# Performance work log

Measured on AMD Instinct MI355X. Metric: run time of the kernel, lower is better.

The kernel has to match this reference:

```python
import jax, jax.numpy as jnp
from jax import lax
import numpy as np

D_MODEL = 1024
BATCH = 1
SEQ = 16384
DEPTH = 4
DEC_BATCH = 32
DEC_SEQ = 16
PAST_LEN = 4096

CHUNK = 64
N_META = 16
Q_BLOCK = 128
EPS = 1e-6
F32 = jnp.float32

MLA_HEADS = 8
QK_NOPE = 64
QK_ROPE = 32
V_HEAD = 64
Q_LORA = 384
KV_LORA = 256
ROPE_THETA = 10000.0
MLA_SCALE = (QK_NOPE + QK_ROPE) ** -0.5
MLA_WIDTH = MLA_HEADS * V_HEAD

GDN_HEADS = 4
GDN_DK = 128
GDN_DV = 128
CONV_W = 4
GDN_WIDTH = GDN_HEADS * GDN_DV
GDN_QKV = GDN_HEADS * (2 * GDN_DK + GDN_DV)

MIX_WIDTH = MLA_WIDTH + GDN_WIDTH
D_FF = -(-8 * D_MODEL // (3 * 256)) * 256

OFF_KV = Q_LORA
OFF_PE = OFF_KV + KV_LORA
OFF_QKV = OFF_PE + QK_ROPE
OFF_Z = OFF_QKV + GDN_QKV
OFF_B = OFF_Z + GDN_WIDTH
OFF_A = OFF_B + GDN_HEADS
IN_WIDTH = OFF_A + GDN_HEADS
IN_OFFSETS = (OFF_KV, OFF_PE, OFF_QKV, OFF_Z, OFF_B, OFF_A)


def rmsnorm(x, w):
    xf = x.astype(F32)
    y = xf * lax.rsqrt(jnp.mean(xf * xf, axis=-1, keepdims=True) + EPS)
    return (y * w.astype(F32)).astype(x.dtype)


def l2norm(x):
    xf = x.astype(F32)
    return xf * lax.rsqrt(jnp.sum(xf * xf, axis=-1, keepdims=True) + EPS)


def rope(x, pos):
    half = QK_ROPE // 2
    inv = ROPE_THETA ** (-jnp.arange(half, dtype=F32) / half)
    ang = pos[:, None] * inv[None, :]
    c = jnp.cos(ang)[None, :, None, :]
    s = jnp.sin(ang)[None, :, None, :]
    xf = x.astype(F32)
    x1, x2 = xf[..., :half], xf[..., half:]
    return jnp.concatenate([x1 * c - x2 * s, x1 * s + x2 * c], axis=-1).astype(x.dtype)


def causal_conv(xpad, w):
    L = xpad.shape[1] - (CONV_W - 1)
    y = xpad[:, 0:L] * w[0]
    for i in range(1, CONV_W):
        y = y + xpad[:, i:i + L] * w[i]
    return jax.nn.silu(y)


def mixer_front(x, pre_w, w_in_l, q_norm_l, kv_norm_l, w_uq_l):
    B, L, _ = x.shape
    xn = rmsnorm(x, pre_w)
    c_q, c_kv, k_rope, qkv, z, b, a = jnp.split(xn @ w_in_l, IN_OFFSETS, axis=-1)
    q = (rmsnorm(c_q, q_norm_l) @ w_uq_l).reshape(B, L, MLA_HEADS, QK_NOPE + QK_ROPE)
    return q, rmsnorm(c_kv, kv_norm_l), k_rope, qkv, z, b, a


def mla_prompt(q, c_kv, k_rope, w_uk_l, w_uv_l, pos, cid):
    B, L = q.shape[:2]
    q_pe = rope(q[..., QK_NOPE:], pos)
    k_pe = rope(k_rope[:, :, None, :], pos)
    k_nope = jnp.einsum('blc,chd->blhd', c_kv, w_uk_l)
    v = jnp.einsum('blc,chd->blhd', c_kv, w_uv_l)
    qf = jnp.concatenate([q[..., :QK_NOPE], q_pe], axis=-1)
    kf = jnp.concatenate([k_nope, jnp.broadcast_to(k_pe, (B, L, MLA_HEADS, QK_ROPE))], axis=-1)
    s_m = jnp.einsum('bqhd,bkhd->bhqk', qf[:, :N_META], kf[:, :N_META]).astype(F32) * MLA_SCALE
    o_m = jnp.einsum('bhqk,bkhd->bqhd', jax.nn.softmax(s_m, axis=-1).astype(v.dtype), v[:, :N_META])
    nq = (L - N_META) // Q_BLOCK
    qb = qf[:, N_META:].reshape(B, nq, Q_BLOCK, MLA_HEADS, QK_NOPE + QK_ROPE).transpose(1, 0, 2, 3, 4)
    qcid = cid[N_META:].reshape(nq, Q_BLOCK)

    def attend(args):
        qblk, qc = args
        s = jnp.einsum('bqhd,bkhd->bhqk', qblk, kf).astype(F32) * MLA_SCALE
        s = jnp.where((cid[None, :] <= qc[:, None])[None, None], s, -jnp.inf)
        p = jax.nn.softmax(s, axis=-1).astype(v.dtype)
        return jnp.einsum('bhqk,bkhd->bqhd', p, v)

    o_f = lax.map(attend, (qb, qcid))
    o_f = o_f.transpose(1, 0, 2, 3, 4).reshape(B, L - N_META, MLA_HEADS, V_HEAD)
    return jnp.concatenate([o_m, o_f], axis=1), k_pe[:, :, 0]


def mla_sample(q, c_kv, k_rope, cache_lat, cache_pe, w_uk_l, w_uv_l, pos):
    q_pe = rope(q[..., QK_NOPE:], pos)
    k_pe = rope(k_rope[:, :, None, :], pos)[:, :, 0]
    cache_lat = cache_lat.astype(c_kv.dtype)
    cache_pe = cache_pe.astype(k_pe.dtype)
    q_lat = jnp.einsum('bthd,chd->bthc', q[..., :QK_NOPE], w_uk_l)
    s_past = jnp.einsum('bthc,bsc->bhts', q_lat, cache_lat) + jnp.einsum('bthr,bsr->bhts', q_pe, cache_pe)
    s_new = jnp.einsum('bthc,bsc->bhts', q_lat, c_kv) + jnp.einsum('bthr,bsr->bhts', q_pe, k_pe)
    s = jnp.concatenate([s_past, s_new], axis=-1).astype(F32) * MLA_SCALE
    p = jax.nn.softmax(s, axis=-1).astype(c_kv.dtype)
    P = cache_lat.shape[1]
    o_lat = jnp.einsum('bhts,bsc->bthc', p[..., :P], cache_lat) + jnp.einsum('bhts,bsc->bthc', p[..., P:], c_kv)
    return jnp.einsum('bthc,chd->bthd', o_lat, w_uv_l), k_pe


def gdn_prepare(u, b, a, a_log_l, dt_bias_l):
    B, L, _ = u.shape
    q, k, v = jnp.split(u.astype(F32), [GDN_HEADS * GDN_DK, 2 * GDN_HEADS * GDN_DK], axis=-1)
    q = l2norm(q.reshape(B, L, GDN_HEADS, GDN_DK)) * (GDN_DK ** -0.5)
    k = l2norm(k.reshape(B, L, GDN_HEADS, GDN_DK))
    v = v.reshape(B, L, GDN_HEADS, GDN_DV)
    beta = jax.nn.sigmoid(b.astype(F32))
    g = -jnp.exp(a_log_l.astype(F32)) * jax.nn.softplus(a.astype(F32) + dt_bias_l.astype(F32))
    return q, k, v, g, beta


def gdn_chunked(q, k, v, g, beta, s0, chunk):
    B, L, H, DK = q.shape
    N = L // chunk
    blk = lambda t: t.reshape((B, N, chunk) + t.shape[2:]).transpose((1, 0, 3, 2) + tuple(range(4, t.ndim + 1)))
    q, k, v, g, beta = blk(q), blk(k), blk(v), blk(g), blk(beta)
    gc = jnp.cumsum(g, axis=-1)
    tri = jnp.tril(jnp.ones((chunk, chunk), bool))
    strict = jnp.tril(jnp.ones((chunk, chunk), bool), k=-1)
    decay = jnp.exp(jnp.where(tri, gc[..., :, None] - gc[..., None, :], -jnp.inf))
    kk = jnp.einsum('nbhid,nbhjd->nbhij', k, k)
    m = jnp.where(strict, beta[..., :, None] * kk * decay, 0.0)
    eye = jnp.eye(chunk, dtype=F32)
    t_mat = lax.linalg.triangular_solve(eye + m, jnp.broadcast_to(eye, m.shape), left_side=True, lower=True)
    u = jnp.einsum('nbhij,nbhjd->nbhid', t_mat, v * beta[..., None])
    w = jnp.einsum('nbhij,nbhjd->nbhid', t_mat, k * (beta * jnp.exp(gc))[..., None])
    qk = jnp.einsum('nbhid,nbhjd->nbhij', q, k) * decay
    qg = q * jnp.exp(gc)[..., None]
    kd = k * jnp.exp(gc[..., -1:] - gc)[..., None]
    glast = jnp.exp(gc[..., -1])

    def step(S, xs):
        u_c, w_c, qk_c, qg_c, kd_c, gl_c = xs
        v_new = u_c - jnp.einsum('bhcd,bhde->bhce', w_c, S)
        o = jnp.einsum('bhcd,bhde->bhce', qg_c, S) + jnp.einsum('bhij,bhje->bhie', qk_c, v_new)
        S = S * gl_c[..., None, None] + jnp.einsum('bhcd,bhce->bhde', kd_c, v_new)
        return S, o

    S, o = lax.scan(step, s0, (u, w, qk, qg, kd, glast))
    o = o.transpose(1, 0, 3, 2, 4).reshape(B, L, H, o.shape[-1])
    return o, S


def gdn_output(o, z, norm_l):
    B, L = o.shape[:2]
    zf = z.astype(F32).reshape(B, L, GDN_HEADS, GDN_DV)
    return (rmsnorm(o, norm_l) * jax.nn.silu(zf)).reshape(B, L, GDN_WIDTH)


def mixer_back(x, o_mla, o_gdn, w_o_l, post_mix_l, pre_ffn_l, w_gate_l, w_up_l, w_down_l, post_ffn_l):
    B, L, _ = x.shape
    mix = jnp.concatenate([o_mla.reshape(B, L, MLA_WIDTH).astype(x.dtype), o_gdn.astype(x.dtype)], axis=-1)
    h = x + rmsnorm(mix @ w_o_l, post_mix_l)
    hn = rmsnorm(h, pre_ffn_l)
    f = (jax.nn.silu(hn @ w_gate_l) * (hn @ w_up_l)) @ w_down_l
    return h + rmsnorm(f, post_ffn_l)


def setup_inputs(seed: int = 0) -> dict:
    key = jax.random.key(seed)
    k = jax.random.split(key, 32)
    nrm = lambda i, shape, scale: jax.random.normal(k[i], shape, F32) * scale
    gain = lambda i, shape: 1.0 + 0.02 * jax.random.normal(k[i], shape, F32)
    dt = jnp.exp(jax.random.uniform(k[14], (DEPTH, GDN_HEADS), F32, np.log(1e-3), np.log(1e-1)))
    return {
        'x_prompt': nrm(0, (BATCH, SEQ, D_MODEL), 1.0),
        'x_sample': nrm(1, (DEC_BATCH, DEC_SEQ, D_MODEL), 1.0),
        'cache_mla_latent': nrm(2, (DEPTH, DEC_BATCH, PAST_LEN, KV_LORA), 1.0),
        'cache_mla_krope': nrm(3, (DEPTH, DEC_BATCH, PAST_LEN, QK_ROPE), 1.0),
        'state_gdn': nrm(4, (DEPTH, DEC_BATCH, GDN_HEADS, GDN_DK, GDN_DV), 0.1),
        'state_gdn_conv': nrm(5, (DEPTH, DEC_BATCH, CONV_W - 1, GDN_QKV), 1.0),
        'meta_tokens': nrm(6, (N_META, D_MODEL), 1.0),
        'pre_mix_norm': gain(7, (DEPTH, D_MODEL)),
        'w_in': nrm(8, (DEPTH, D_MODEL, IN_WIDTH), D_MODEL ** -0.5),
        'q_norm': gain(9, (DEPTH, Q_LORA)),
        'kv_norm': gain(10, (DEPTH, KV_LORA)),
        'w_uq': nrm(11, (DEPTH, Q_LORA, MLA_HEADS * (QK_NOPE + QK_ROPE)), Q_LORA ** -0.5),
        'w_uk': nrm(12, (DEPTH, KV_LORA, MLA_HEADS, QK_NOPE), KV_LORA ** -0.5),
        'w_uv': nrm(13, (DEPTH, KV_LORA, MLA_HEADS, V_HEAD), KV_LORA ** -0.5),
        'conv_w': nrm(15, (DEPTH, CONV_W, GDN_QKV), CONV_W ** -0.5),
        'a_log': jnp.log(jax.random.uniform(k[16], (DEPTH, GDN_HEADS), F32, 1.0, 16.0)),
        'dt_bias': jnp.log(jnp.expm1(dt)),
        'gdn_norm': gain(17, (DEPTH, GDN_DV)),
        'w_o': nrm(18, (DEPTH, MIX_WIDTH, D_MODEL), MIX_WIDTH ** -0.5),
        'post_mix_norm': gain(19, (DEPTH, D_MODEL)),
        'pre_ffn_norm': gain(20, (DEPTH, D_MODEL)),
        'w_gate': nrm(21, (DEPTH, D_MODEL, D_FF), D_MODEL ** -0.5),
        'w_up': nrm(22, (DEPTH, D_MODEL, D_FF), D_MODEL ** -0.5),
        'w_down': nrm(23, (DEPTH, D_FF, D_MODEL), D_FF ** -0.5),
        'post_ffn_norm': gain(24, (DEPTH, D_MODEL)),
    }


def reference(x_prompt, x_sample, cache_mla_latent, cache_mla_krope, state_gdn, state_gdn_conv,
              meta_tokens, pre_mix_norm, w_in, q_norm, kv_norm, w_uq, w_uk, w_uv,
              conv_w, a_log, dt_bias, gdn_norm, w_o, post_mix_norm,
              pre_ffn_norm, w_gate, w_up, w_down, post_ffn_norm):
    B = x_prompt.shape[0]
    T = x_sample.shape[1]
    xp = jnp.concatenate([jnp.broadcast_to(meta_tokens.astype(x_prompt.dtype)[None], (B, N_META, D_MODEL)), x_prompt], axis=1)
    L = xp.shape[1]
    idx = jnp.arange(L)
    cid = jnp.where(idx < N_META, -1, (idx - N_META) // CHUNK)
    pos_p = idx.astype(F32)
    pos_s = (N_META + PAST_LEN + jnp.arange(T)).astype(F32)
    gpad = (-N_META) % CHUNK
# ... rest of the reference not shown
```

## Files before the change

### kernel.hip

```cpp
#include <hip/hip_runtime.h>
#include <hip/hip_cooperative_groups.h>
#include <cstdio>
namespace cg = cooperative_groups;

#ifndef ONE_LAUNCH
#define ONE_LAUNCH 1
#endif
#ifndef PROBE_MASK
#define PROBE_MASK 0
#endif
#ifndef PROBE_FLAGS
#define PROBE_FLAGS 0
#endif

#define DI __device__ __forceinline__
typedef unsigned short ushort_t;
typedef short bf16x8 __attribute__((ext_vector_type(8)));
typedef short s16x4 __attribute__((ext_vector_type(4)));
typedef float f32x16 __attribute__((ext_vector_type(16)));
typedef float f32x2v __attribute__((ext_vector_type(2)));
typedef __bf16 bf16x2v __attribute__((ext_vector_type(2)));
typedef unsigned u32x4 __attribute__((ext_vector_type(4)));
#define MFMA(a, b, c) __builtin_amdgcn_mfma_f32_32x32x16_bf16((a), (b), (c), 0, 0, 0)

constexpr int DM = 1024, LTOK = 16400, DEPTH = 4, DECB = 32, DECT = 16, PAST = 4096;
constexpr int POFF = 48, PEND = 16448, SOFF = 16512, MTOT = 17024;
constexpr int NCH = 257, NITEM = NCH * 4;
constexpr int INP = 2816, DFF = 2816;
constexpr int OFF_KV = 384, OFF_PE = 640, OFF_QKV = 672, OFF_Z = 2208, OFF_B = 2720, OFF_A = 2724, INW = 2728;
constexpr float EPS = 1e-6f;
constexpr float QSCALE = 0.10206207261596577f * 1.4426950408889634f;
constexpr int SMEM_BYTES = 75776 + 16;

constexpr size_t OUT_YP = 0;
constexpr size_t OUT_YS = OUT_YP + (size_t)16384 * 1024;
constexpr size_t OUT_PLAT = OUT_YS + (size_t)512 * 1024;
constexpr size_t OUT_PPE = OUT_PLAT + (size_t)4 * LTOK * 256;
constexpr size_t OUT_PGDN = OUT_PPE + (size_t)4 * LTOK * 32;
constexpr size_t OUT_PCONV = OUT_PGDN + (size_t)4 * 4 * 128 * 128;
constexpr size_t OUT_SLAT = OUT_PCONV + (size_t)4 * 3 * 1536;
constexpr size_t OUT_SPE = OUT_SLAT + (size_t)4 * 32 * 16 * 256;
constexpr size_t OUT_SGDN = OUT_SPE + (size_t)4 * 32 * 16 * 32;
constexpr size_t OUT_SCONV = OUT_SGDN + (size_t)4 * 32 * 4 * 128 * 128;

constexpr size_t al256(size_t x) { return (x + 255) & ~(size_t)255; }
constexpr size_t E_WT_IN = 0;
constexpr size_t E_WT_UQ = E_WT_IN + (size_t)2816 * 1024;
constexpr size_t E_WUQ_BF = E_WT_UQ + (size_t)768 * 384;
constexpr size_t E_WT_UKV = E_WUQ_BF + (size_t)384 * 768;
constexpr size_t E_WUK_BF = E_WT_UKV + (size_t)1024 * 256;
constexpr size_t E_WUV_BF = E_WUK_BF + (size_t)256 * 512;
constexpr size_t E_WABS = E_WUV_BF + (size_t)256 * 512;
constexpr size_t E_WT_O = E_WABS + (size_t)2048 * 384;
constexpr size_t E_WT_OS = E_WT_O + (size_t)1024 * 1024;
constexpr size_t E_WT_GU = E_WT_OS + (size_t)1024 * 2560;
constexpr size_t E_WT_DOWN = E_WT_GU + (size_t)5632 * 1024;
constexpr size_t E_WL = E_WT_DOWN + (size_t)1024 * 2816;

constexpr size_t O_CTR = 0;
constexpr size_t O_BAR = 1024;
constexpr size_t O_W = 16384;
constexpr size_t O_X = al256(O_W + 4 * E_WL * 2);
constexpr size_t O_XN = al256(O_X + (size_t)MTOT * 1024 * 4);
constexpr size_t O_PROJ = al256(O_XN + (size_t)MTOT * 1024 * 2);
constexpr size_t O_CQN = al256(O_PROJ + (size_t)MTOT * INP * 4);
constexpr size_t O_CKV = al256(O_CQN + (size_t)MTOT * 384 * 2);
constexpr size_t O_KPE = al256(O_CKV + (size_t)MTOT * 256 * 2);
constexpr size_t O_QF = al256(O_KPE + (size_t)MTOT * 32 * 2);
constexpr size_t O_QL = al256(O_QF + (size_t)MTOT * 768 * 2);
constexpr size_t O_KF = al256(O_QL + (size_t)512 * 2048 * 2);
constexpr size_t O_VV = al256(O_KF + (size_t)SOFF * 768 * 2);
constexpr size_t O_GQ = al256(O_VV + (size_t)SOFF * 512 * 2);
constexpr size_t O_GK = al256(O_GQ + (size_t)MTOT * 512 * 4);
constexpr size_t O_GV = al256(O_GK + (size_t)MTOT * 512 * 4);
constexpr size_t O_GB = al256(O_GV + (size_t)MTOT * 512 * 4);
constexpr size_t O_GG = al256(O_GB + (size_t)MTOT * 4 * 4);
constexpr size_t O_UT = al256(O_GG + (size_t)MTOT * 4 * 4);
constexpr size_t O_WN = al256(O_UT + (size_t)NITEM * 8192 * 4);
constexpr size_t O_QG = al256(O_WN + (size_t)NITEM * 8192 * 2);
constexpr size_t O_KDT = al256(O_QG + (size_t)NITEM * 8192 * 2);
constexpr size_t O_QKM = al256(O_KDT + (size_t)NITEM * 8192 * 2);
constexpr size_t O_GL = al256(O_QKM + (size_t)NITEM * 4096 * 2);
constexpr size_t O_OG = al256(O_GL + (size_t)NITEM * 4);
constexpr size_t O_MIX = al256(O_OG + (size_t)MTOT * 512 * 4);
constexpr size_t O_MIXS = al256(O_MIX + (size_t)MTOT * 1024 * 2);
constexpr size_t O_PO = al256(O_MIXS + (size_t)512 * 2560 * 2);
constexpr size_t O_PML = al256(O_PO + (size_t)32 * 8 * 128 * 256 * 4);
constexpr size_t O_OMIX = al256(O_PML + (size_t)32 * 8 * 128 * 2 * 4);
constexpr size_t O_ACT = al256(O_OMIX + (size_t)MTOT * 1024 * 4);
constexpr size_t O_X2 = al256(O_ACT + (size_t)MTOT * DFF * 2);
constexpr size_t O_AN = al256(O_X2 + (size_t)MTOT * 1024 * 4);
constexpr size_t O_BN = al256(O_AN + (size_t)NITEM * 16384 * 2);
constexpr size_t O_SPK = al256(O_BN + (size_t)NITEM * 16384 * 4);
constexpr size_t O_END = al256(O_SPK + (size_t)NITEM * 32768);

struct Params {
  const float *x_prompt, *x_sample, *cache_lat, *cache_pe, *state_gdn, *state_conv, *meta, *pre_mix, *w_in, *q_norm,
      *kv_norm, *w_uq, *w_uk, *w_uv, *conv_w, *a_log, *dt_bias, *gdn_norm, *w_o, *post_mix, *pre_ffn, *w_gate, *w_up,
      *w_down, *post_ffn;
  float* out;
  char* ws;
};

DI unsigned pk2(float a, float b) { f32x2v f = {a, b}; bf16x2v r = __builtin_convertvector(f, bf16x2v); return __builtin_bit_cast(unsigned, r); }
DI ushort_t f2bf(float x) { return (ushort_t)(pk2(x, 0.f) & 0xffffu); }
// ... 468 lines not shown
  ushort_t* KDTs = (ushort_t*)(smem + 53248);
  ushort_t* QKM = (ushort_t*)(P.ws + O_QKM) + (size_t)item * 4096;
  float* GL = (float*)(P.ws + O_GL);
  ushort_t* Ks = (ushort_t*)smem;
  ushort_t* Qs = Ks + 64 * 136;
  float* Ms = (float*)(smem + 34816);
  float* gcs = (float*)(smem + 52224);
  float* bts = gcs + 64;
  float* egs = bts + 64;
  const int tid = get_tid(), lane = tid & 63, wave = tid >> 6, r = lane & 31, h = lane >> 5;
  const int n = item >> 2, hd = item & 3, row0 = 64 * n;
  __syncthreads();
  if (wave == 0) {
    float x = GG[(size_t)(row0 + lane) * 4 + hd];
    const float bt = GB[(size_t)(row0 + lane) * 4 + hd];
#pragma unroll
    for (int d = 1; d < 64; d <<= 1) { float y = __shfl_up(x, d, 64); if (lane >= d) x += y; }
    gcs[lane] = x; bts[lane] = bt; egs[lane] = __expf(x);
    if (lane == 63) GL[item] = __expf(x);
  }
#pragma unroll
  for (int i = 0; i < 8; ++i) {
    const int idx = tid + 256 * i, row = idx >> 5, c4 = (idx & 31) * 4;
    const float4 kv = *(const float4*)(GK + (size_t)(row0 + row) * 512 + hd * 128 + c4);
    const float4 qv = *(const float4*)(GQ + (size_t)(row0 + row) * 512 + hd * 128 + c4);
    *(uint2*)(Ks + row * 136 + c4) = make_uint2(pk2(kv.x, kv.y), pk2(kv.z, kv.w));
    *(uint2*)(Qs + row * 136 + c4) = make_uint2(pk2(qv.x, qv.y), pk2(qv.z, qv.w));
  }
  __syncthreads();
  {
    const int bi = wave >> 1, bj = wave & 1;
    f32x16 kk = zero16(), qk = zero16();
#pragma unroll
    for (int s = 0; s < 8; ++s) {
      const bf16x8 bfr = *(const bf16x8*)(Ks + (32 * bj + r) * 136 + 16 * s + 8 * h);
      const bf16x8 ak = *(const bf16x8*)(Ks + (32 * bi + r) * 136 + 16 * s + 8 * h);
      const bf16x8 aq = *(const bf16x8*)(Qs + (32 * bi + r) * 136 + 16 * s + 8 * h);
      kk = MFMA(ak, bfr, kk); qk = MFMA(aq, bfr, qk);
    }
    const int j = 32 * bj + r;
    const float gcj = gcs[j];
#pragma unroll
    for (int rg = 0; rg < 16; ++rg) {
      const int i = 32 * bi + crow(rg, h);
      const float dec = (j <= i) ? __expf(gcs[i] - gcj) : 0.f;
      Ms[j * 68 + i] = (j < i) ? bts[i] * kk[rg] * dec : 0.f;
      QKM[i * 64 + j] = f2bf(qk[rg] * dec);
    }
  }
#pragma unroll
  for (int i = 0; i < 8; ++i) {
    const int idx = tid + 256 * i, row = idx >> 5, c4 = (idx & 31) * 4;
    const float4 qv = *(const float4*)(GQ + (size_t)(row0 + row) * 512 + hd * 128 + c4);
    const float e = egs[row];
    *(uint2*)(QG + row * 128 + c4) = make_uint2(pk2(qv.x * e, qv.y * e), pk2(qv.z * e, qv.w * e));
  }
  {
    const int dk = tid & 127, ch = tid >> 7;
    const float gl = gcs[63];
    unsigned pkd[16];
#pragma unroll
    for (int cc = 0; cc < 16; ++cc) {
      const int c0 = 32 * ch + 2 * cc;
      const float a = GK[(size_t)(row0 + c0) * 512 + hd * 128 + dk] * __expf(gl - gcs[c0]);
      const float b = GK[(size_t)(row0 + c0 + 1) * 512 + hd * 128 + dk] * __expf(gl - gcs[c0 + 1]);
      pkd[cc] = pk2(a, b);
    }
#pragma unroll
    for (int q4 = 0; q4 < 4; ++q4)
      *(uint4*)(KDTs + dk * 72 + 32 * ch + 8 * q4) = make_uint4(pkd[4 * q4], pkd[4 * q4 + 1], pkd[4 * q4 + 2], pkd[4 * q4 + 3]);
  }
  __syncthreads();
  {
    const int col = tid & 127;
    const bool isW = tid >= 128;
    float x[64];
    const float* rsrc = (isW ? GK : GV) + (size_t)row0 * 512 + hd * 128 + col;
#pragma unroll
    for (int c = 0; c < 64; ++c) x[c] = rsrc[(size_t)c * 512];
#pragma unroll
    for (int c = 0; c < 64; ++c) x[c] *= bts[c] * (isW ? egs[c] : 1.f);
#pragma unroll
    for (int j = 0; j < 63; ++j) {
      float4 mc[16];
#pragma unroll
      for (int q4 = ((j + 1) >> 2); q4 < 16; ++q4) mc[q4] = *(const float4*)(Ms + j * 68 + 4 * q4);
      __builtin_amdgcn_sched_barrier(0);
      const float xj = x[j];
#pragma unroll
      for (int q4 = ((j + 1) >> 2); q4 < 16; ++q4) {
        const int i4 = 4 * q4;
        if (i4 + 0 > j) x[i4 + 0] -= mc[q4].x * xj;
        if (i4 + 1 > j) x[i4 + 1] -= mc[q4].y * xj;
        if (i4 + 2 > j) x[i4 + 2] -= mc[q4].z * xj;
        if (i4 + 3 > j) x[i4 + 3] -= mc[q4].w * xj;
      }
      __builtin_amdgcn_sched_barrier(0);
    }
    __syncthreads();
    if (!isW) {
#pragma unroll
      for (int c = 0; c < 64; c += 4) *(float4*)(UT + col * 64 + c) = make_float4(x[c], x[c + 1], x[c + 2], x[c + 3]);
#pragma unroll
      for (int c = 0; c < 64; c += 8)
        *(uint4*)(UTs + col * 72 + c) = make_uint4(pk2(x[c], x[c + 1]), pk2(x[c + 2], x[c + 3]), pk2(x[c + 4], x[c + 5]), pk2(x[c + 6], x[c + 7]));
    } else {
#pragma unroll
      for (int c = 0; c < 64; ++c) WN[c * 128 + col] = f2bf(-x[c]);
#pragma unroll
      for (int c = 0; c < 64; c += 8)
        *(uint4*)(WTs + col * 72 + c) = make_uint4(pk2(-x[c], -x[c + 1]), pk2(-x[c + 2], -x[c + 3]), pk2(-x[c + 4], -x[c + 5]), pk2(-x[c + 6], -x[c + 7]));
    }
  }
  __syncthreads();
  {
    const int bi = wave;
    const float gl = __expf(gcs[63]);
    bf16x8 kf[4];
#pragma unroll
    for (int sx = 0; sx < 4; ++sx) kf[sx] = *(const bf16x8*)(KDTs + (32 * bi + r) * 72 + 16 * sx + 8 * h);
#pragma unroll
    for (int bj = 0; bj < 4; ++bj) {
      f32x16 ab = zero16(), aa = zero16();
#pragma unroll
      for (int sx = 0; sx < 4; ++sx) {
        ab = MFMA(kf[sx], *(const bf16x8*)(UTs + (32 * bj + r) * 72 + 16 * sx + 8 * h), ab);
        aa = MFMA(*(const bf16x8*)(WTs + (32 * bj + r) * 72 + 16 * sx + 8 * h), kf[sx], aa);
      }
#pragma unroll
      for (int g = 0; g < 4; ++g) {
        *(float4*)(BN + (((bi * 4 + bj) * 4 + g) * 64 + lane) * 4) = make_float4(ab[4 * g], ab[4 * g + 1], ab[4 * g + 2], ab[4 * g + 3]);
        float a0 = aa[4 * g], a1 = aa[4 * g + 1], a2 = aa[4 * g + 2], a3 = aa[4 * g + 3];
        if (bi == bj) {
          const int jb = 8 * g + 4 * h;
          if (jb == r) a0 += gl;
          if (jb + 1 == r) a1 += gl;
          if (jb + 2 == r) a2 += gl;
          if (jb + 3 == r) a3 += gl;
        }
        *(uint2*)(AN + (32 * bi + r) * 128 + 32 * bj + 8 * g + 4 * h) = make_uint2(pk2(a0, a1), pk2(a2, a3));
      }
    }
  }
}

DI void gdn_sample(const Params& P, int l, int item, char* smem) {
  const float* GQ = (const float*)(P.ws + O_GQ); const float* GK = (const float*)(P.ws + O_GK); const float* GV = (const float*)(P.ws + O_GV);
  const float* GB = (const float*)(P.ws + O_GB); const float* GG = (const float*)(P.ws + O_GG);
  float* OG = (float*)(P.ws + O_OG);
  float* ks = (float*)smem;
  float* qs = ks + 2048;
  float* vs = qs + 2048;
  float* egb = vs + 2048;
  float* red = egb + 32;
  float* red2 = red + 256;
  const int tid = get_tid(), dv = tid & 127, half = tid >> 7;
  const int b = item >> 2, hd = item & 3, row0 = SOFF + 16 * b;
  __syncthreads();
#pragma unroll
  for (int i = 0; i < 8; ++i) {
    const int idx = tid + 256 * i, t = idx >> 7, c = idx & 127;
    ks[idx] = GK[(size_t)(row0 + t) * 512 + hd * 128 + c];
    qs[idx] = GQ[(size_t)(row0 + t) * 512 + hd * 128 + c];
    vs[idx] = GV[(size_t)(row0 + t) * 512 + hd * 128 + c];
  }
  if (tid < 16) { egb[2 * tid] = expf(GG[(size_t)(row0 + tid) * 4 + hd]); egb[2 * tid + 1] = GB[(size_t)(row0 + tid) * 4 + hd]; }
  const size_t sbase = ((((size_t)l * 32 + b) * 4 + hd) * 128 + 64 * half) * 128 + dv;
  float S[64];
#pragma unroll
  for (int i = 0; i < 64; ++i) S[i] = P.state_gdn[sbase + (size_t)i * 128];
  __syncthreads();
  for (int t = 0; t < 16; ++t) {
    const float eg = egb[2 * t], bt = egb[2 * t + 1];
    const float* kt = ks + t * 128 + 64 * half;
    const float* qt = qs + t * 128 + 64 * half;
    float acc = 0.f;
#pragma unroll
    for (int i = 0; i < 64; ++i) { S[i] *= eg; acc += kt[i] * S[i]; }
    red[half * 128 + dv] = acc;
    __syncthreads();
    const float kS = red[dv] + red[128 + dv];
    const float d = bt * (vs[t * 128 + dv] - kS);
    float acc2 = 0.f;
#pragma unroll
    for (int i = 0; i < 64; ++i) { S[i] += kt[i] * d; acc2 += qt[i] * S[i]; }
    red2[half * 128 + dv] = acc2;
    __syncthreads();
    if (half == 0) OG[(size_t)(row0 + t) * 512 + hd * 128 + dv] = red2[dv] + red2[128 + dv];
  }
#pragma unroll
  for (int i = 0; i < 64; ++i) P.out[OUT_SGDN + sbase + (size_t)i * 128] = S[i];
}

DI void gdn_scan(const Params& P, int l, int item, char* smem) {
  const ushort_t* ANg = (const ushort_t*)(P.ws + O_AN);
  const float* BNg = (const float*)(P.ws + O_BN);
  u32x4* SPK = (u32x4*)(P.ws + O_SPK);
  ushort_t* ST = (ushort_t*)smem;
  const int tid = get_tid(), lane = tid & 63, b = tid >> 6, r = lane & 31, h = lane >> 5;
  const int hd = item >> 2, dvs = item & 3;
  __syncthreads();
  for (int i = tid; i < 32 * 136 / 2; i += 256) ((unsigned*)ST)[i] = 0u;
  {
    const u32x4 z = {0u, 0u, 0u, 0u};
    SPK[((((size_t)(0 * 4 + hd) * 4 + dvs) * 4 + b) * 2 + 0) * 64 + lane] = z;
    SPK[((((size_t)(0 * 4 + hd) * 4 + dvs) * 4 + b) * 2 + 1) * 64 + lane] = z;
  }
  bf16x8 Ac[8]; f32x16 Bc;
  {
    const int it = hd;
#pragma unroll
    for (int sx = 0; sx < 8; ++sx) Ac[sx] = *(const bf16x8*)(ANg + (size_t)it * 16384 + (32 * b + r) * 128 + 16 * sx + 8 * h);
#pragma unroll
    for (int g = 0; g < 4; ++g) {
      const float4 t = *(const float4*)(BNg + (size_t)it * 16384 + (((b * 4 + dvs) * 4 + g) * 64 + lane) * 4);
      Bc[4 * g] = t.x; Bc[4 * g + 1] = t.y; Bc[4 * g + 2] = t.z; Bc[4 * g + 3] = t.w;
    }
  }
  f32x16 acc = zero16();
  for (int n = 0; n < NCH; ++n) {
    const int cur = n & 1;
    bf16x8 An[8]; f32x16 Bn;
    {
      const int it = (n + 1 < NCH ? n + 1 : n) * 4 + hd;
#pragma unroll
      for (int sx = 0; sx < 8; ++sx) An[sx] = *(const bf16x8*)(ANg + (size_t)it * 16384 + (32 * b + r) * 128 + 16 * sx + 8 * h);
#pragma unroll
      for (int g = 0; g < 4; ++g) {
        const float4 t = *(const float4*)(BNg + (size_t)it * 16384 + (((b * 4 + dvs) * 4 + g) * 64 + lane) * 4);
        Bn[4 * g] = t.x; Bn[4 * g + 1] = t.y; Bn[4 * g + 2] = t.z; Bn[4 * g + 3] = t.w;
      }
    }
    __syncthreads();
    const ushort_t* Sc = ST + cur * (32 * 136);
    f32x16 a0 = Bc, a1 = zero16();
#pragma unroll
    for (int sx = 0; sx < 8; sx += 2) {
      a0 = MFMA(Ac[sx], *(const bf16x8*)(Sc + r * 136 + 16 * sx + 8 * h), a0);
      a1 = MFMA(Ac[sx + 1], *(const bf16x8*)(Sc + r * 136 + 16 * (sx + 1) + 8 * h), a1);
    }
#pragma unroll
    for (int i = 0; i < 16; ++i) acc[i] = a0[i] + a1[i];
    const u32x4 p0 = __builtin_bit_cast(u32x4, pack8<0>(acc));
    const u32x4 p1 = __builtin_bit_cast(u32x4, pack8<1>(acc));
    ushort_t* Sn = ST + (cur ^ 1) * (32 * 136) + r * 136 + 32 * b + 4 * h;
    *(uint2*)(Sn) = make_uint2(p0[0], p0[1]);
    *(uint2*)(Sn + 8) = make_uint2(p0[2], p0[3]);
    *(uint2*)(Sn + 16) = make_uint2(p1[0], p1[1]);
    *(uint2*)(Sn + 24) = make_uint2(p1[2], p1[3]);
    if (n + 1 < NCH) {
      SPK[((((size_t)((n + 1) * 4 + hd) * 4 + dvs) * 4 + b) * 2 + 0) * 64 + lane] = p0;
      SPK[((((size_t)((n + 1) * 4 + hd) * 4 + dvs) * 4 + b) * 2 + 1) * 64 + lane] = p1;
    }
#pragma unroll
    for (int sx = 0; sx < 8; ++sx) Ac[sx] = An[sx];
    Bc = Bn;
  }
#pragma unroll
  for (int i = 0; i < 16; ++i)
    P.out[OUT_PGDN + (((size_t)l * 4 + hd) * 128 + 32 * b + crow(i, h)) * 128 + 32 * dvs + r] = acc[i];
}

DI void gdn_out(const Params& P, int l, int item, char* smem) {
  const float* UTg = (const float*)(P.ws + O_UT);
  const ushort_t* WNg = (const ushort_t*)(P.ws + O_WN); const ushort_t* QGg = (const ushort_t*)(P.ws + O_QG);
  const ushort_t* QKMg = (const ushort_t*)(P.ws + O_QKM);
  const u32x4* SPK = (const u32x4*)(P.ws + O_SPK);
  const ushort_t* PROJ = (const ushort_t*)(P.ws + O_PROJ);
  ushort_t* MIX = (ushort_t*)(P.ws + O_MIX);
// ... 278 lines not shown
        float4 t[4];
#pragma unroll
        for (int i = 0; i < 4; ++i) t[i] = *(const float4*)(lat + (size_t)(tid + 256 * (4 * bt + i)) * 4);
#pragma unroll
        for (int i = 0; i < 4; ++i) {
          const int c = tid + 256 * (4 * bt + i), row = c >> 6, c4 = (c & 63) * 4;
          *(uint2*)(Kt + row * KP + c4) = make_uint2(pk2(t[i].x, t[i].y), pk2(t[i].z, t[i].w));
        }
      }
      const float* pe = cpe + (size_t)ti * 64 * 32;
#pragma unroll
      for (int i = 0; i < 2; ++i) {
        const int c = tid + 256 * i, row = c >> 3, c4 = (c & 7) * 4;
        const float4 t = *(const float4*)(pe + (size_t)c * 4);
        *(uint2*)(Kt + row * KP + 256 + c4) = make_uint2(pk2(t.x, t.y), pk2(t.z, t.w));
      }
    } else {
#pragma unroll
      for (int i = 0; i < 9; ++i) {
        const int c = tid + 256 * i, row = c / 36, cc = c % 36;
        uint4 v = make_uint4(0u, 0u, 0u, 0u);
        if (row < 16) {
          if (cc < 32) v = *(const uint4*)(CKV + (size_t)(SOFF + 16 * b + row) * 256 + cc * 8);
          else v = *(const uint4*)(KPE + (size_t)(SOFF + 16 * b + row) * 32 + (cc - 32) * 8);
        }
        *(uint4*)(Kt + row * KP + cc * 8) = v;
      }
    }
    __syncthreads();
    f32x16 st[2]; st[0] = zero16(); st[1] = zero16();
#pragma unroll
    for (int s = 0; s < 18; ++s) {
      const bf16x8 qv = *(const bf16x8*)(Qs + (32 * qb + r) * KP + 16 * s + 8 * h);
#pragma unroll
      for (int kb = 0; kb < 2; ++kb) st[kb] = MFMA(*(const bf16x8*)(Kt + (32 * kb + r) * KP + 16 * s + 8 * h), qv, st[kb]);
    }
    if (ti == 8) {
#pragma unroll
      for (int kb = 0; kb < 2; ++kb)
#pragma unroll
        for (int i = 0; i < 16; ++i) if (32 * kb + crow(i, h) >= 16) st[kb][i] = -1e30f;
    }
    softmax_pv_simple<4>(st, o, m, lsum, Kt, KP, 128 * dvh, lane);
  }
  const float lt = swap_sum(lsum);
  const int gq = 64 * hg + 32 * qb + r;
  const size_t pbase = ((size_t)(b * 8 + sp) * 128 + gq);
  if (dvh == 0 && h == 0) { PML[pbase * 2] = m; PML[pbase * 2 + 1] = lt; }
#pragma unroll
  for (int db = 0; db < 4; ++db)
#pragma unroll
    for (int g = 0; g < 4; ++g)
      *(float4*)(PO + pbase * 256 + 128 * dvh + 32 * db + 8 * g + 4 * h) = make_float4(o[db][4 * g], o[db][4 * g + 1], o[db][4 * g + 2], o[db][4 * g + 3]);
}


DI bool tile_swz(int t, int MT, int NT, int& mt, int& nt) {
  const int G = gridDim.x, b = blockIdx.x;
  int u = t;
  if ((G & 7) == 0) u = (t / G) * G + (b & 7) * (G >> 3) + (b >> 3);
  if (u >= MT * NT) return false;
  const int full = (NT >> 3) * MT * 8;
  if (u < full) { const int g = u / (MT * 8), rem = u % (MT * 8); mt = rem >> 3; nt = g * 8 + (rem & 7); }
  else { const int rem = u - full, w = NT & 7; mt = rem / w; nt = (NT >> 3) * 8 + rem % w; }
  return true;
}
DI int round_up_grid(int n) { const int G = gridDim.x; return ((n + G - 1) / G) * G; }

DI void phase_g1(const Params& P, int l, char* smem) {
  const ushort_t* Wl = (const ushort_t*)(P.ws + O_W) + (size_t)l * E_WL;
  for (int t = blockIdx.x; t < round_up_grid(133 * 11); t += gridDim.x) {
    int mt, nt; if (!tile_swz(t, 133, 11, mt, nt)) continue;
    gemm_tile_w((const ushort_t*)(P.ws + O_XN), 1024, Wl + E_WT_IN, 1024, 1024, mt * 128, nt * 256, smem, EpiBF16{(ushort_t*)(P.ws + O_PROJ), INP, 1.f});
  }
}

DI void phase_mid(const Params& P, int l, char* smem, int flags) {
  const ushort_t* Wl = (const ushort_t*)(P.ws + O_W) + (size_t)l * E_WL;
  const ushort_t* CQN = (const ushort_t*)(P.ws + O_CQN);
  constexpr int N_G2 = 133 * 6, N_G2S = 4 * 16, N_G3 = 129 * 8, N_PREP = NITEM, N_GS = 128;
  constexpr int TOT = N_G2 + N_G2S + N_G3 + N_PREP + N_GS;
  for (int t0 = blockIdx.x; t0 < TOT; t0 += gridDim.x) {
    int t = t0;
    if (t < N_PREP) { if (flags == 0 || flags == 4) gdn_prep(P, t, smem); continue; }
    t -= N_PREP;
    if (t < N_GS) { if (flags == 0 || flags == 5) gdn_sample(P, l, t, smem); continue; }
    if (!(flags == 0 || flags == 6)) continue;
    t -= N_GS;
    if (t < N_G3) { gemm_tile((const ushort_t*)(P.ws + O_CKV), 256, Wl + E_WT_UKV, 256, 256, (t / 8) * 128, (t % 8) * 128, smem, EpiKV{(ushort_t*)(P.ws + O_KF), (ushort_t*)(P.ws + O_VV)}); continue; }
    t -= N_G3;
    if (t < N_G2) { gemm_tile(CQN, 384, Wl + E_WT_UQ, 384, 384, (t / 6) * 128, (t % 6) * 128, smem, EpiQ{(ushort_t*)(P.ws + O_QF)}); continue; }
    t -= N_G2;
    gemm_tile(CQN, 384, Wl + E_WABS, 384, 384, SOFF + (t / 16) * 128, (t % 16) * 128, smem, EpiBF16{(ushort_t*)(P.ws + O_QL) - (size_t)SOFF * 2048, 2048, QSCALE});
  }
}

DI void phase_mix(const Params& P, int l, char* smem, int flags) {
  int* ctr = (int*)(P.ws + O_CTR) + l * 16;
  volatile int* slot = (volatile int*)(smem + 75776);
  const int myq = (int)(xcc_id_early() & 7u);
  if (threadIdx.x == 0) slot[1] = 0;
  while (true) {
    __syncthreads();
    if (threadIdx.x == 0) {
      int stg = slot[1], code = -1;
      while (stg < 10) {
        if (stg == 0) { const int t = atomicAdd(&ctr[0], 1); if (t < 16) { code = t; break; } stg = 1; }
        else if (stg == 2) { const int t = atomicAdd(&ctr[9], 1); if (t < 512) { code = 16 + 1032 + t; break; } stg = 3; }
        else { const int q = (stg == 1) ? myq : ((myq + stg - 2) & 7); const int t = atomicAdd(&ctr[1 + q], 1); if (t < 129) { code = 16 + (128 - t) * 8 + q; break; } ++stg; }
      }
      slot[1] = stg; slot[0] = code;
    }
    __syncthreads();
    int t = slot[0];
    if (t < 0) break;
    if (t < 16) { if (flags == 0 || flags == 1) gdn_scan(P, l, t, smem); continue; }
    t -= 16;
    if (t < 1032) { if (flags == 0 || flags == 2) attn_prompt(P, t >> 3, t & 7, smem); continue; }
    t -= 1032;
    if (flags == 0 || flags == 3) attn_sample(P, l, t >> 4, (t >> 1) & 7, t & 1, smem);
  }
}

DI void phase_gate(const Params& P, int l, char* smem) {
  const float* OG = (const float*)(P.ws + O_OG); const ushort_t* PROJ = (const ushort_t*)(P.ws + O_PROJ);
  ushort_t* MIX = (ushort_t*)(P.ws + O_MIX); ushort_t* MIXS = (ushort_t*)(P.ws + O_MIXS);
  const float* PO = (const float*)(P.ws + O_PO); const float* PML = (const float*)(P.ws + O_PML);
  const int tid = get_tid(), lane = tid & 63, gw = blockIdx.x * 4 + (tid >> 6), nw = gridDim.x * 4;
  for (int t = blockIdx.x; t < NITEM; t += gridDim.x) gdn_out(P, l, t, smem);
  for (int row = SOFF + gw; row < MTOT; row += nw) {
    const bool valid = row_valid(row);
#pragma unroll
    for (int hd = 0; hd < 4; ++hd) {
      float o0 = 0.f, o1 = 0.f, z0 = 0.f, z1 = 0.f;
      if (valid) {
        o0 = OG[(size_t)row * 512 + hd * 128 + lane]; o1 = OG[(size_t)row * 512 + hd * 128 + 64 + lane];
        z0 = bf2f(PROJ[(size_t)row * INP + OFF_Z + hd * 128 + lane]); z1 = bf2f(PROJ[(size_t)row * INP + OFF_Z + hd * 128 + 64 + lane]);
      }
      const float ss = wave_sum(o0 * o0 + o1 * o1);
      const float rstd = rsqrtf(ss * (1.f / 128.f) + EPS);
      const float v0 = o0 * rstd * P.gdn_norm[l * 128 + lane] * siluf(z0);
      const float v1 = o1 * rstd * P.gdn_norm[l * 128 + 64 + lane] * siluf(z1);
      if (row < SOFF) { MIX[(size_t)row * 1024 + 512 + hd * 128 + lane] = f2bf(v0); MIX[(size_t)row * 1024 + 512 + hd * 128 + 64 + lane] = f2bf(v1); }
      else { MIXS[(size_t)(row - SOFF) * 2560 + 2048 + hd * 128 + lane] = f2bf(v0); MIXS[(size_t)(row - SOFF) * 2560 + 2048 + hd * 128 + 64 + lane] = f2bf(v1); }
    }
  }
  for (int it = gw; it < 32 * 128; it += nw) {
    const int b = it >> 7, gq = it & 127, head = gq >> 4, tok = gq & 15;
    float ms[8], mx = -1e30f;
#pragma unroll
    for (int sp = 0; sp < 8; ++sp) { ms[sp] = PML[((size_t)(b * 8 + sp) * 128 + gq) * 2]; mx = fmaxf(mx, ms[sp]); }
    float L = 0.f; float4 acc = make_float4(0.f, 0.f, 0.f, 0.f);
#pragma unroll
    for (int sp = 0; sp < 8; ++sp) {
      const float w = __builtin_amdgcn_exp2f(ms[sp] - mx);
      L += w * PML[((size_t)(b * 8 + sp) * 128 + gq) * 2 + 1];
      const float4 t = *(const float4*)(PO + ((size_t)(b * 8 + sp) * 128 + gq) * 256 + lane * 4);
      acc.x += w * t.x; acc.y += w * t.y; acc.z += w * t.z; acc.w += w * t.w;
    }
    const float inv = 1.f / L;
    *(uint2*)(MIXS + (size_t)(16 * b + tok) * 2560 + head * 256 + lane * 4) = make_uint2(pk2(acc.x * inv, acc.y * inv), pk2(acc.z * inv, acc.w * inv));
  }
}

DI void phase_g6(const Params& P, int l, char* smem) {
  const ushort_t* Wl = (const ushort_t*)(P.ws + O_W) + (size_t)l * E_WL;
  ushort_t* OMIX = (ushort_t*)(P.ws + O_OMIX);
  for (int t = blockIdx.x; t < round_up_grid(133 * 16); t += gridDim.x) {
    int mt, n2; if (!tile_swz(t, 133, 16, mt, n2)) continue;
    const int nt = n2 >> 1, ks = n2 & 1;
    ushort_t* dst = OMIX + (size_t)ks * MTOT * 1024;
    if (mt < 129) gemm_tile((const ushort_t*)(P.ws + O_MIX) + ks * 512, 1024, Wl + E_WT_O + ks * 512, 1024, 512, mt * 128, nt * 128, smem, EpiBF16{dst, 1024, 1.f});
    else gemm_tile((const ushort_t*)(P.ws + O_MIXS) - (size_t)SOFF * 2560 + ks * 1280, 2560, Wl + E_WT_OS + ks * 1280, 2560, 1280, mt * 128, nt * 128, smem, EpiBF16{dst, 1024, 1.f});
  }
}

DI void phase_resid(const Params& P, const float* w1, const float* w2, bool final_out, bool first) {
  const ushort_t* OMIX = (const ushort_t*)(P.ws + O_OMIX);
  const float* X = (const float*)(P.ws + (first ? O_X : O_X2)); float* XO = (float*)(P.ws + (first ? O_X2 : O_X)); ushort_t* XN = (ushort_t*)(P.ws + O_XN);
  const int tid = get_tid(), lane = tid & 63, gw = blockIdx.x * 4 + (tid >> 6), nw = gridDim.x * 4;
  for (int row = gw; row < MTOT; row += nw) {
    const bool valid = row_valid(row);
    float v[16], ss = 0.f;
#pragma unroll
    for (int j = 0; j < 4; ++j) {
      const uint2 t = *(const uint2*)(OMIX + (size_t)row * 1024 + 4 * lane + 256 * j);
      const uint2 t2 = *(const uint2*)(OMIX + (size_t)MTOT * 1024 + (size_t)row * 1024 + 4 * lane + 256 * j);
      v[4 * j] = __uint_as_float(t.x << 16) + __uint_as_float(t2.x << 16); v[4 * j + 1] = __uint_as_float(t.x & 0xffff0000u) + __uint_as_float(t2.x & 0xffff0000u);
      v[4 * j + 2] = __uint_as_float(t.y << 16) + __uint_as_float(t2.y << 16); v[4 * j + 3] = __uint_as_float(t.y & 0xffff0000u) + __uint_as_float(t2.y & 0xffff0000u);
    }
#pragma unroll
    for (int i = 0; i < 16; ++i) { v[i] = valid ? v[i] : 0.f; ss += v[i] * v[i]; }
    ss = wave_sum(ss);
    const float rstd = rsqrtf(ss * (1.f / 1024.f) + EPS);
#pragma unroll
    for (int j = 0; j < 4; ++j) {
      const int c = 4 * lane + 256 * j;
      const float4 xv = *(const float4*)(X + (size_t)row * 1024 + c);
      const float4 wv = *(const float4*)(w1 + c);
      v[4 * j] = xv.x + v[4 * j] * rstd * wv.x; v[4 * j + 1] = xv.y + v[4 * j + 1] * rstd * wv.y;
      v[4 * j + 2] = xv.z + v[4 * j + 2] * rstd * wv.z; v[4 * j + 3] = xv.w + v[4 * j + 3] * rstd * wv.w;
    }
    if (final_out) {
      if (valid) {
        float* dst = nullptr;
        if (row >= SOFF) dst = P.out + OUT_YS + (size_t)(row - SOFF) * 1024;
        else if (row >= POFF + 16) dst = P.out + OUT_YP + (size_t)(row - POFF - 16) * 1024;
        if (dst) {
#pragma unroll
          for (int j = 0; j < 4; ++j) *(float4*)(dst + 4 * lane + 256 * j) = make_float4(v[4 * j], v[4 * j + 1], v[4 * j + 2], v[4 * j + 3]);
        }
      }
    } else {
      norm_store_row(v, XO + (size_t)row * 1024, XN + (size_t)row * 1024, w2, lane, valid);
    }
  }
}

DI void phase_g7(const Params& P, int l, char* smem) {
  const ushort_t* Wl = (const ushort_t*)(P.ws + O_W) + (size_t)l * E_WL;
  for (int t = blockIdx.x; t < round_up_grid(133 * 22); t += gridDim.x) {
    int mt, nt; if (!tile_swz(t, 133, 22, mt, nt)) continue;
    gemm_tile_w((const ushort_t*)(P.ws + O_XN), 1024, Wl + E_WT_GU, 1024, 1024, mt * 128, nt * 256, smem, EpiSwiGLU{(ushort_t*)(P.ws + O_ACT)});
  }
}
DI void phase_g8(const Params& P, int l, char* smem) {
  const ushort_t* Wl = (const ushort_t*)(P.ws + O_W) + (size_t)l * E_WL;
  for (int t = blockIdx.x; t < round_up_grid(133 * 16); t += gridDim.x) {
    int mt, n2; if (!tile_swz(t, 133, 16, mt, n2)) continue;
    const int nt = n2 >> 1, ks = n2 & 1;
    gemm_tile((const ushort_t*)(P.ws + O_ACT) + ks * 1408, DFF, Wl + E_WT_DOWN + ks * 1408, DFF, 1408, mt * 128, nt * 128, smem,
              EpiBF16{(ushort_t*)(P.ws + O_OMIX) + (size_t)ks * MTOT * 1024, 1024, 1.f});
  }
}

#define XB_TMO      128
#define XB_XCNT(j)  (256  + 64 * (j))
#define XB_XSUB(j)  (1280 + 64 * (j))
#define XB_XGEN(j)  (2304 + 64 * (j))
#define XB_TOP      3328
#define XB_TOPGEN   3392
#define XCD_BAR_WORDS 3456
#define XB_SPIN_CAP (1u << 22)
#define LAS __attribute__((address_space(3)))
DI unsigned xb_ld(unsigned* p) { return __hip_atomic_load(p, __ATOMIC_RELAXED, __HIP_MEMORY_SCOPE_AGENT); }
DI unsigned xb_add(unsigned* p, unsigned v) { return __hip_atomic_fetch_add(p, v, __ATOMIC_RELAXED, __HIP_MEMORY_SCOPE_AGENT); }
DI unsigned xb_xcc_id() { return (unsigned)__builtin_amdgcn_s_getreg((3 << 11) | 20) & 0xFu; }
#define XB_SPIN(cond, bar) do { unsigned _sp = 0; while (cond) { __builtin_amdgcn_s_sleep(1); \
    if ((++_sp & 255u) == 0u) { if (xb_ld(&(bar)[XB_TMO])) break; if (_sp > XB_SPIN_CAP) { atomicAdd(&(bar)[XB_TMO], 1u); break; } } } } while (0)
struct XcdBarrier { unsigned* bar; unsigned x; volatile LAS unsigned* st; };
DI XcdBarrier xcd_barrier_post(unsigned* bar, volatile LAS unsigned* st) {
  XcdBarrier b; b.bar = bar; b.x = xb_xcc_id(); b.st = st;
  if (threadIdx.x == 0) (void)xb_add(&bar[XB_XCNT(b.x)], 1u);
  return b;
}
DI void xcd_barrier_complete(unsigned* bar, unsigned x, unsigned& nloc, unsigned& nx) {
  const unsigned G = gridDim.x * gridDim.y * gridDim.z;
  unsigned sum, cnt, mine, sp = 0u;
  for (;;) {
    sum = 0u; cnt = 0u; mine = 0u;
#pragma unroll
    for (unsigned j = 0; j < 16; ++j) { const unsigned c = xb_ld(&bar[XB_XCNT(j)]); sum += c; cnt += (c > 0u) ? 1u : 0u; mine = (j == x) ? c : mine; }
    if (sum == G) break;
    __builtin_amdgcn_s_sleep(1);
    if ((++sp & 255u) == 0u) { if (xb_ld(&bar[XB_TMO])) break; if (sp > XB_SPIN_CAP) { atomicAdd(&bar[XB_TMO], 1u); break; } }
  }
  nloc = mine > 0u ? mine : 1u; nx = cnt > 0u ? cnt : 1u;
}
DI void xcd_barrier(const XcdBarrier& b) {
  asm volatile("s_waitcnt vmcnt(0)" ::: "memory");
  __syncthreads();
  if (threadIdx.x == 0) {
    unsigned* bar = b.bar;
    __builtin_amdgcn_s_waitcnt(0);
    unsigned nloc = b.st[0], nx = b.st[1];
    if (nloc == 0u) { xcd_barrier_complete(bar, b.x, nloc, nx); b.st[0] = nloc; b.st[1] = nx; }
    const unsigned old = xb_add(&bar[XB_XSUB(b.x)], 1u);
    const unsigned gen = old / nloc;
    if (old + 1u == (gen + 1u) * nloc) {
      __builtin_amdgcn_fence(__ATOMIC_RELEASE, "agent");
      asm volatile("s_waitcnt vmcnt(0)" ::: "memory");
      const unsigned og = xb_add(&bar[XB_TOP], 1u);
      const unsigned tg = og / nx;
      if (og + 1u == (tg + 1u) * nx) xb_add(&bar[XB_TOPGEN], 1u);
      else XB_SPIN(xb_ld(&bar[XB_TOPGEN]) == tg, bar);
      __builtin_amdgcn_fence(__ATOMIC_ACQUIRE, "agent");
      xb_add(&bar[XB_XGEN(b.x)], 1u);
      asm volatile("s_waitcnt vmcnt(0)" ::: "memory");
    } else {
      XB_SPIN(xb_ld(&bar[XB_XGEN(b.x)]) == gen, bar);
      __builtin_amdgcn_fence(__ATOMIC_ACQUIRE, "agent");
      asm volatile("s_waitcnt vmcnt(0)" ::: "memory");
    }
  }
  __syncthreads();
}

// ... 74 lines not shown
```

Baseline: 7.573 ms.

## Batch residual-norm row loads, vectorise GDN sample recurrence, reorder mid-phase work

The residual+RMSNorm phase now processes three rows per wave, issuing all their global loads up front and hoisting the norm weight vectors out of the row loop, so more memory traffic is in flight at once. The decode GDN recurrence reads k and q as float4 vectors and splits its dot products across four accumulators to shorten dependency chains. The mid phase schedules the sample GDN items before the prep items so the serial per-token work starts earlier. The cost is higher register pressure in the residual loop and a slightly different floating-point summation order.

```diff
diff --git a/kernel.hip b/kernel.hip
--- a/kernel.hip
+++ b/kernel.hip
@@ -21,6 +21,7 @@
 typedef float f32x2v __attribute__((ext_vector_type(2)));
 typedef __bf16 bf16x2v __attribute__((ext_vector_type(2)));
 typedef unsigned u32x4 __attribute__((ext_vector_type(4)));
+typedef float f32x4v __attribute__((ext_vector_type(4)));
 #define MFMA(a, b, c) __builtin_amdgcn_mfma_f32_32x32x16_bf16((a), (b), (c), 0, 0, 0)
 
 constexpr int DM = 1024, LTOK = 16400, DEPTH = 4, DECB = 32, DECT = 16, PAST = 4096;
@@ -655,9 +656,9 @@
     for (int c = 0; c < 64; ++c) x[c] *= bts[c] * (isW ? egs[c] : 1.f);
 #pragma unroll
     for (int j = 0; j < 63; ++j) {
-      float4 mc[16];
-#pragma unroll
-      for (int q4 = ((j + 1) >> 2); q4 < 16; ++q4) mc[q4] = *(const float4*)(Ms + j * 68 + 4 * q4);
+      f32x4v mc[16];
+#pragma unroll
+      for (int q4 = ((j + 1) >> 2); q4 < 16; ++q4) mc[q4] = *(const f32x4v*)(Ms + j * 68 + 4 * q4);
       __builtin_amdgcn_sched_barrier(0);
       const float xj = x[j];
 #pragma unroll
@@ -745,19 +746,29 @@
   __syncthreads();
   for (int t = 0; t < 16; ++t) {
     const float eg = egb[2 * t], bt = egb[2 * t + 1];
-    const float* kt = ks + t * 128 + 64 * half;
-    const float* qt = qs + t * 128 + 64 * half;
-    float acc = 0.f;
-#pragma unroll
-    for (int i = 0; i < 64; ++i) { S[i] *= eg; acc += kt[i] * S[i]; }
-    red[half * 128 + dv] = acc;
+    const f32x4v* kt4 = (const f32x4v*)(ks + t * 128 + 64 * half);
+    const f32x4v* qt4 = (const f32x4v*)(qs + t * 128 + 64 * half);
+    f32x4v kv[16];
+#pragma unroll
+    for (int i4 = 0; i4 < 16; ++i4) kv[i4] = kt4[i4];
+    float a0 = 0.f, a1 = 0.f, a2 = 0.f, a3 = 0.f;
+#pragma unroll
+    for (int i4 = 0; i4 < 16; ++i4) {
+      S[4 * i4] *= eg; S[4 * i4 + 1] *= eg; S[4 * i4 + 2] *= eg; S[4 * i4 + 3] *= eg;
+      a0 += kv[i4].x * S[4 * i4]; a1 += kv[i4].y * S[4 * i4 + 1]; a2 += kv[i4].z * S[4 * i4 + 2]; a3 += kv[i4].w * S[4 * i4 + 3];
+    }
+    red[half * 128 + dv] = (a0 + a1) + (a2 + a3);
     __syncthreads();
     const float kS = red[dv] + red[128 + dv];
     const float d = bt * (vs[t * 128 + dv] - kS);
-    float acc2 = 0.f;
-#pragma unroll
-    for (int i = 0; i < 64; ++i) { S[i] += kt[i] * d; acc2 += qt[i] * S[i]; }
-    red2[half * 128 + dv] = acc2;
+    float b0 = 0.f, b1 = 0.f, b2 = 0.f, b3 = 0.f;
+#pragma unroll
+    for (int i4 = 0; i4 < 16; ++i4) {
+      const f32x4v qv = qt4[i4];
+      S[4 * i4] += kv[i4].x * d; S[4 * i4 + 1] += kv[i4].y * d; S[4 * i4 + 2] += kv[i4].z * d; S[4 * i4 + 3] += kv[i4].w * d;
+      b0 += qv.x * S[4 * i4]; b1 += qv.y * S[4 * i4 + 1]; b2 += qv.z * S[4 * i4 + 2]; b3 += qv.w * S[4 * i4 + 3];
+    }
+    red2[half * 128 + dv] = (b0 + b1) + (b2 + b3);
     __syncthreads();
     if (half == 0) OG[(size_t)(row0 + t) * 512 + hd * 128 + dv] = red2[dv] + red2[128 + dv];
   }
@@ -1202,11 +1213,11 @@
   constexpr int TOT = N_G2 + N_G2S + N_G3 + N_PREP + N_GS;
   for (int t0 = blockIdx.x; t0 < TOT; t0 += gridDim.x) {
     int t = t0;
+    if (t < N_GS) { if (flags == 0 || flags == 5) gdn_sample(P, l, t, smem); continue; }
+    t -= N_GS;
     if (t < N_PREP) { if (flags == 0 || flags == 4) gdn_prep(P, t, smem); continue; }
+    if (!(flags == 0 || flags == 6)) continue;
     t -= N_PREP;
-    if (t < N_GS) { if (flags == 0 || flags == 5) gdn_sample(P, l, t, smem); continue; }
-    if (!(flags == 0 || flags == 6)) continue;
-    t -= N_GS;
     if (t < N_G3) { gemm_tile((const ushort_t*)(P.ws + O_CKV), 256, Wl + E_WT_UKV, 256, 256, (t / 8) * 128, (t % 8) * 128, smem, EpiKV{(ushort_t*)(P.ws + O_KF), (ushort_t*)(P.ws + O_VV)}); continue; }
     t -= N_G3;
     if (t < N_G2) { gemm_tile(CQN, 384, Wl + E_WT_UQ, 384, 384, (t / 6) * 128, (t % 6) * 128, smem, EpiQ{(ushort_t*)(P.ws + O_QF)}); continue; }
@@ -1296,43 +1307,68 @@
 }
 
 DI void phase_resid(const Params& P, const float* w1, const float* w2, bool final_out, bool first) {
-  const ushort_t* OMIX = (const ushort_t*)(P.ws + O_OMIX);
-  const float* X = (const float*)(P.ws + (first ? O_X : O_X2)); float* XO = (float*)(P.ws + (first ? O_X2 : O_X)); ushort_t* XN = (ushort_t*)(P.ws + O_XN);
+  const ushort_t* __restrict__ OMIX = (const ushort_t*)(P.ws + O_OMIX);
+  const float* __restrict__ X = (const float*)(P.ws + (first ? O_X : O_X2)); float* XO = (float*)(P.ws + (first ? O_X2 : O_X)); ushort_t* XN = (ushort_t*)(P.ws + O_XN);
   const int tid = get_tid(), lane = tid & 63, gw = blockIdx.x * 4 + (tid >> 6), nw = gridDim.x * 4;
-  for (int row = gw; row < MTOT; row += nw) {
-    const bool valid = row_valid(row);
-    float v[16], ss = 0.f;
-#pragma unroll
-    for (int j = 0; j < 4; ++j) {
-      const uint2 t = *(const uint2*)(OMIX + (size_t)row * 1024 + 4 * lane + 256 * j);
-      const uint2 t2 = *(const uint2*)(OMIX + (size_t)MTOT * 1024 + (size_t)row * 1024 + 4 * lane + 256 * j);
-      v[4 * j] = __uint_as_float(t.x << 16) + __uint_as_float(t2.x << 16); v[4 * j + 1] = __uint_as_float(t.x & 0xffff0000u) + __uint_as_float(t2.x & 0xffff0000u);
-      v[4 * j + 2] = __uint_as_float(t.y << 16) + __uint_as_float(t2.y << 16); v[4 * j + 3] = __uint_as_float(t.y & 0xffff0000u) + __uint_as_float(t2.y & 0xffff0000u);
-    }
-#pragma unroll
-    for (int i = 0; i < 16; ++i) { v[i] = valid ? v[i] : 0.f; ss += v[i] * v[i]; }
-    ss = wave_sum(ss);
-    const float rstd = rsqrtf(ss * (1.f / 1024.f) + EPS);
-#pragma unroll
-    for (int j = 0; j < 4; ++j) {
-      const int c = 4 * lane + 256 * j;
-      const float4 xv = *(const float4*)(X + (size_t)row * 1024 + c);
-      const float4 wv = *(const float4*)(w1 + c);
-      v[4 * j] = xv.x + v[4 * j] * rstd * wv.x; v[4 * j + 1] = xv.y + v[4 * j + 1] * rstd * wv.y;
-      v[4 * j + 2] = xv.z + v[4 * j + 2] * rstd * wv.z; v[4 * j + 3] = xv.w + v[4 * j + 3] * rstd * wv.w;
-    }
-    if (final_out) {
-      if (valid) {
-        float* dst = nullptr;
-        if (row >= SOFF) dst = P.out + OUT_YS + (size_t)(row - SOFF) * 1024;
-        else if (row >= POFF + 16) dst = P.out + OUT_YP + (size_t)(row - POFF - 16) * 1024;
-        if (dst) {
-#pragma unroll
-          for (int j = 0; j < 4; ++j) *(float4*)(dst + 4 * lane + 256 * j) = make_float4(v[4 * j], v[4 * j + 1], v[4 * j + 2], v[4 * j + 3]);
+  f32x4v w1v[4], w2v[4];
+#pragma unroll
+  for (int j = 0; j < 4; ++j) { w1v[j] = *(const f32x4v*)(w1 + 4 * lane + 256 * j); w2v[j] = *(const f32x4v*)(w2 + 4 * lane + 256 * j); }
+  constexpr int NR = 3;
+  for (int row0 = gw; row0 < MTOT; row0 += NR * nw) {
+    uint2 ta[NR][4], tb[NR][4]; f32x4v xv[NR][4];
+#pragma unroll
+    for (int rr = 0; rr < NR; ++rr) {
+      const int row = min(row0 + rr * nw, MTOT - 1);
+#pragma unroll
+      for (int j = 0; j < 4; ++j) {
+        ta[rr][j] = *(const uint2*)(OMIX + (size_t)row * 1024 + 4 * lane + 256 * j);
+        tb[rr][j] = *(const uint2*)(OMIX + (size_t)MTOT * 1024 + (size_t)row * 1024 + 4 * lane + 256 * j);
+        xv[rr][j] = *(const f32x4v*)(X + (size_t)row * 1024 + 4 * lane + 256 * j);
+      }
+    }
+#pragma unroll
+    for (int rr = 0; rr < NR; ++rr) {
+      const int row = row0 + rr * nw;
+      if (row >= MTOT) break;
+      const bool valid = row_valid(row);
+      float v[16], ss = 0.f;
+#pragma unroll
+      for (int j = 0; j < 4; ++j) {
+        v[4 * j] = bflo(ta[rr][j].x) + bflo(tb[rr][j].x); v[4 * j + 1] = bfhi(ta[rr][j].x) + bfhi(tb[rr][j].x);
+        v[4 * j + 2] = bflo(ta[rr][j].y) + bflo(tb[rr][j].y); v[4 * j + 3] = bfhi(ta[rr][j].y) + bfhi(tb[rr][j].y);
+      }
+#pragma unroll
+      for (int i = 0; i < 16; ++i) { v[i] = valid ? v[i] : 0.f; ss += v[i] * v[i]; }
+      ss = wave_sum(ss);
+      const float rstd = rsqrtf(ss * (1.f / 1024.f) + EPS);
+      float s2 = 0.f;
+#pragma unroll
+      for (int j = 0; j < 4; ++j) {
+        v[4 * j] = xv[rr][j].x + v[4 * j] * rstd * w1v[j].x; v[4 * j + 1] = xv[rr][j].y + v[4 * j + 1] * rstd * w1v[j].y;
+        v[4 * j + 2] = xv[rr][j].z + v[4 * j + 2] * rstd * w1v[j].z; v[4 * j + 3] = xv[rr][j].w + v[4 * j + 3] * rstd * w1v[j].w;
+      }
+#pragma unroll
+      for (int i = 0; i < 16; ++i) { v[i] = valid ? v[i] : 0.f; s2 += v[i] * v[i]; }
+      if (final_out) {
+        if (valid) {
+          float* dst = nullptr;
+          if (row >= SOFF) dst = P.out + OUT_YS + (size_t)(row - SOFF) * 1024;
+          else if (row >= POFF + 16) dst = P.out + OUT_YP + (size_t)(row - POFF - 16) * 1024;
+          if (dst) {
+#pragma unroll
+            for (int j = 0; j < 4; ++j) *(float4*)(dst + 4 * lane + 256 * j) = make_float4(v[4 * j], v[4 * j + 1], v[4 * j + 2], v[4 * j + 3]);
+          }
         }
-      }
-    } else {
-      norm_store_row(v, XO + (size_t)row * 1024, XN + (size_t)row * 1024, w2, lane, valid);
+      } else {
+        s2 = wave_sum(s2);
+        const float rs2 = rsqrtf(s2 * (1.f / 1024.f) + EPS);
+#pragma unroll
+        for (int j = 0; j < 4; ++j) {
+          const int c = 4 * lane + 256 * j;
+          *(float4*)(XO + (size_t)row * 1024 + c) = make_float4(v[4 * j], v[4 * j + 1], v[4 * j + 2], v[4 * j + 3]);
+          *(uint2*)(XN + (size_t)row * 1024 + c) = make_uint2(pk2(v[4 * j] * rs2 * w2v[j].x, v[4 * j + 1] * rs2 * w2v[j].y), pk2(v[4 * j + 2] * rs2 * w2v[j].z, v[4 * j + 3] * rs2 * w2v[j].w));
+        }
+      }
     }
   }
 }
```

New measurement: 7.460 ms. Within noise of the previous version (-1.5%).
